# Kernel optimization log

Measured on AMD Instinct MI355X. Metric: run time of the kernel, lower is better.

Reference implementation:

```python
import math
import jax, jax.numpy as jnp
from jax import lax

D_MODEL = 2048
BATCH = 16
SEQ = 2048
DEPTH = 2

A_HEADS = 8
A_HEAD_DIM = 64
A_Q_RANK = 384
A_KV_RANK = 256
IDX_HEADS = 16
IDX_DIM = 64
DSA_TOPK = 256
DSA_Q_BLOCK = 128
SSM_GROUP = 16
SSM_GROUPS = 32
SSM_WIDTH = SSM_GROUP * SSM_GROUPS
SSM_STATE = 64
C_HEADS = 8
C_HEAD_DIM = 64
MOBA_BLOCK = 256
MOBA_TOPK = 3
MOBA_Q_BLOCK = 32
N_BRANCH = 3
BRANCH_WIDTH = 512
D_FF = 256 * math.ceil(8 * D_MODEL / 3 / 256)
CONV_WIDTH = 3
REL_BUCKETS = 32
REL_MAX_DIST = 128
LN_EPS = 1e-5
NEG_INF = -1e30
DEEPNORM_ALPHA = (2 * DEPTH) ** 0.25
DEEPNORM_BETA = (8 * DEPTH) ** -0.25
IN_SPLITS = (A_Q_RANK, A_KV_RANK, IDX_DIM, IDX_HEADS, SSM_WIDTH,
             C_HEADS * C_HEAD_DIM, C_HEADS * C_HEAD_DIM, C_HEADS * C_HEAD_DIM,
             N_BRANCH * D_MODEL)
IN_WIDTH = sum(IN_SPLITS)


F32 = jnp.float32


def _split_points(sizes):
    pts, acc = [], 0
    for s in sizes[:-1]:
        acc += s
        pts.append(acc)
    return pts


def layer_norm(x, g, b):
    xf = x.astype(F32)
    mu = xf.mean(-1, keepdims=True)
    var = jnp.square(xf - mu).mean(-1, keepdims=True)
    return ((xf - mu) * lax.rsqrt(var + LN_EPS) * g.astype(F32) + b.astype(F32)).astype(x.dtype)


def rms_norm(x, g):
    xf = x.astype(F32)
    return (xf * lax.rsqrt(jnp.mean(xf * xf, -1, keepdims=True) + LN_EPS) * g.astype(F32)).astype(x.dtype)


def t5_bucket(dist):
    n = jnp.maximum(dist, 0)
    exact = REL_BUCKETS // 2
    log_ratio = jnp.log(jnp.maximum(n, 1).astype(F32) / exact) / math.log(REL_MAX_DIST / exact)
    large = jnp.minimum(exact + (log_ratio * (REL_BUCKETS - exact)).astype(jnp.int32), REL_BUCKETS - 1)
    return jnp.where(n < exact, n, large)


def to_chunks(a, q):
    return jnp.moveaxis(a.reshape(a.shape[0], a.shape[1] // q, q, *a.shape[2:]), 1, 0)


def from_chunks(a):
    a = jnp.moveaxis(a, 0, 1)
    return a.reshape(a.shape[0], a.shape[1] * a.shape[2], *a.shape[3:])


def dsa_mixer(c_q, c_kv, k_idx, w_idx, w_uq, w_uk, w_uv, w_qidx, bias_tab):
    Bn, T, _ = c_q.shape
    n_top = min(DSA_TOPK, T // 4)
    q = jnp.einsum('btr,rhd->bthd', c_q, w_uq)
    q_lat = jnp.einsum('bthd,chd->bthc', q, w_uk) * A_HEAD_DIM ** -0.5
    q_idx = jnp.einsum('btr,rhd->bthd', c_q, w_qidx) * IDX_DIM ** -0.5
    w_idx = w_idx * IDX_HEADS ** -0.5
    key_pos = jnp.arange(T)

    def attend(args):
        ql, qi, wi, qpos = args
        rel = jax.nn.relu(jnp.einsum('bqhd,bsd->bqhs', qi, k_idx))
        score = jnp.einsum('bqh,bqhs->bqs', wi, rel).astype(F32)
        score = jnp.where(qpos[:, None] >= key_pos[None, :], score, -jnp.inf)
        _, idx = lax.top_k(score, n_top)
        kv = jax.vmap(lambda c, i: c[i])(c_kv, idx)
        dist = qpos[None, :, None] - idx
        logits = (jnp.einsum('bqhc,bqkc->bqhk', ql, kv).astype(F32)
                  + jnp.moveaxis(bias_tab[t5_bucket(dist)].astype(F32), -1, 2))
        logits = jnp.where((dist >= 0)[:, :, None, :], logits, NEG_INF)
        p = jax.nn.softmax(logits, axis=-1).astype(c_kv.dtype)
        return jnp.einsum('bqhk,bqkc->bqhc', p, kv)

    pos = jnp.arange(T).reshape(T // DSA_Q_BLOCK, DSA_Q_BLOCK)
    o_lat = from_chunks(lax.map(attend, (to_chunks(q_lat, DSA_Q_BLOCK), to_chunks(q_idx, DSA_Q_BLOCK),
                                         to_chunks(w_idx, DSA_Q_BLOCK), pos)))
    o = jnp.einsum('bthc,chd->bthd', o_lat, w_uv)
    return o.reshape(Bn, T, A_HEADS * A_HEAD_DIM)


def s5_mixer(u, lam_re, lam_im, log_step, b_re, b_im, c_re, c_im, d_skip, w_glu, b_glu):
    Bn, T, _ = u.shape
    uf = u.astype(F32).reshape(Bn, T, SSM_GROUPS, SSM_GROUP)
    lam = lax.complex(lam_re.astype(F32), lam_im.astype(F32))
    step = jnp.exp(log_step.astype(F32))[:, None]
    lam_bar = jnp.exp(lam * step)
    b_bar = ((lam_bar - 1.0) / lam)[:, :, None] * lax.complex(b_re.astype(F32), b_im.astype(F32))
    bu = jnp.einsum('btgp,gnp->btgn', uf.astype(jnp.complex64), b_bar)
    a = jnp.broadcast_to(lam_bar, (1, T) + lam_bar.shape)

    def combine(l, r):
        return l[0] * r[0], r[0] * l[1] + r[1]

    _, state = lax.associative_scan(combine, (a, bu), axis=1)
    c = lax.complex(c_re.astype(F32), c_im.astype(F32))
    y = jnp.real(jnp.einsum('btgn,gpn->btgp', state, c)) + d_skip.astype(F32).reshape(SSM_GROUPS, SSM_GROUP) * uf
    y = jax.nn.gelu(y.reshape(Bn, T, SSM_WIDTH)).astype(u.dtype)
    return y * jax.nn.sigmoid(y @ w_glu + b_glu)


def moba_mixer(q, k, v, bias_tab):
    Bn, T, H, Dh = q.shape
    n_blk = -(-T // MOBA_BLOCK)
    pad = ((0, 0), (0, n_blk * MOBA_BLOCK - T), (0, 0), (0, 0))
    k_p, v_p = jnp.pad(k, pad), jnp.pad(v, pad)
    k_mean = k_p.astype(F32).reshape(Bn, n_blk, MOBA_BLOCK, H, Dh).mean(2)
    own = jnp.arange(T) // MOBA_BLOCK
    gate = jnp.einsum('bthd,bnhd->bthn', q.astype(F32), k_mean)
    past = jnp.arange(n_blk)[None, :] < own[:, None]
    gate = jnp.where(past[None, :, None, :], gate, -jnp.inf)
    n_sel = min(MOBA_TOPK, n_blk)
    _, sel = lax.top_k(gate, n_sel)
    k_bh = jnp.transpose(k_p.reshape(Bn, n_blk, MOBA_BLOCK, H, Dh), (0, 3, 1, 2, 4))
    v_bh = jnp.transpose(v_p.reshape(Bn, n_blk, MOBA_BLOCK, H, Dh), (0, 3, 1, 2, 4))
    scale = Dh ** -0.5
    tab_t = bias_tab.astype(F32).T
    head_ix = jnp.arange(H)[None, :, None, None, None]
    gather = jax.vmap(jax.vmap(lambda blocks, s: blocks[s]))

    def attend(args):
        qc, selc, start = args
        qpos = start + jnp.arange(MOBA_Q_BLOCK)
        own_blk = start // MOBA_BLOCK
        ob = own_blk * MOBA_BLOCK
        k_own = lax.dynamic_slice_in_dim(k_p, ob, MOBA_BLOCK, axis=1)
        v_own = lax.dynamic_slice_in_dim(v_p, ob, MOBA_BLOCK, axis=1)
        d_own = qpos[:, None] - (ob + jnp.arange(MOBA_BLOCK))[None, :]
        l_own = jnp.einsum('bqhd,bshd->bhqs', qc, k_own).astype(F32) * scale + tab_t[:, t5_bucket(d_own)]
        l_own = jnp.where(d_own >= 0, l_own, NEG_INF)
        sel_bh = jnp.transpose(selc, (0, 2, 1, 3))
        k_sel = gather(k_bh, sel_bh)
        v_sel = gather(v_bh, sel_bh)
        d_sel = qpos[:, None, None] - (sel_bh[..., None] * MOBA_BLOCK + jnp.arange(MOBA_BLOCK))
        l_sel = (jnp.einsum('bqhd,bhqjsd->bhqjs', qc, k_sel).astype(F32) * scale
                 + tab_t[head_ix, t5_bucket(d_sel)])
        l_sel = jnp.where((sel_bh < own_blk)[..., None], l_sel, NEG_INF)
        logits = jnp.concatenate([l_own, l_sel.reshape(Bn, H, MOBA_Q_BLOCK, n_sel * MOBA_BLOCK)], axis=-1)
        p = jax.nn.softmax(logits, axis=-1).astype(v.dtype)
        p_own = p[..., :MOBA_BLOCK]
        p_sel = p[..., MOBA_BLOCK:].reshape(Bn, H, MOBA_Q_BLOCK, n_sel, MOBA_BLOCK)
        return (jnp.einsum('bhqs,bshd->bqhd', p_own, v_own)
                + jnp.einsum('bhqjs,bhqjsd->bqhd', p_sel, v_sel))

    starts = jnp.arange(T // MOBA_Q_BLOCK) * MOBA_Q_BLOCK
    o = from_chunks(lax.map(attend, (to_chunks(q, MOBA_Q_BLOCK), to_chunks(sel, MOBA_Q_BLOCK), starts)))
    return o.reshape(Bn, T, H * Dh)


def mixer_block(x, rel_bias, w_in, cq_gain, ckv_gain, w_uq, w_uk, w_uv, w_qidx,
                lam_re, lam_im, log_step, b_re, b_im, c_re, c_im, d_skip, w_glu, b_glu,
                w_branch, w_out):
    Bn, T, _ = x.shape
    h = jnp.einsum('btd,dn->btn', x, w_in)
    c_q, c_kv, k_idx, w_idx, u, q_c, k_c, v_c, g = jnp.split(h, _split_points(IN_SPLITS), axis=-1)
    o_a = dsa_mixer(rms_norm(c_q, cq_gain), rms_norm(c_kv, ckv_gain), k_idx, w_idx,
                    w_uq, w_uk, w_uv, w_qidx, rel_bias[:, :A_HEADS])
    o_b = s5_mixer(u, lam_re, lam_im, log_step, b_re, b_im, c_re, c_im, d_skip, w_glu, b_glu)
    head_shape = (Bn, T, C_HEADS, C_HEAD_DIM)
    o_c = moba_mixer(q_c.reshape(head_shape), k_c.reshape(head_shape), v_c.reshape(head_shape),
                     rel_bias[:, A_HEADS:])
    o = jnp.stack([o_a, o_b, o_c], axis=2)
    y = jnp.einsum('btnc,ncd->btnd', o, w_branch)
    gate = jax.nn.sigmoid(g.reshape(Bn, T, N_BRANCH, D_MODEL))
    merged = jnp.einsum('btnd,btnd->btd', gate, y)
    return merged @ w_out


def conv_ffn(x, w_up, conv_w, conv_b, w_down):
    T = x.shape[1]
    h = x @ w_up
    hp = jnp.pad(h, ((0, 0), (CONV_WIDTH - 1, 0), (0, 0)))
    h = conv_b + sum(hp[:, j:j + T] * conv_w[j] for j in range(CONV_WIDTH))
    a, val = jnp.split(h, 2, axis=-1)
    return (jax.nn.gelu(a) * val) @ w_down


def setup_inputs(seed: int = 0) -> dict:
    key = jax.random.key(seed)
    ks = iter(jax.random.split(key, 40))

    def nrm(shape, scale):
        return jax.random.normal(next(ks), shape, F32) * scale

    L = DEPTH
    beta = DEEPNORM_BETA
    x = nrm((BATCH, SEQ, D_MODEL), 1.0)
    rel_bias = nrm((REL_BUCKETS, A_HEADS + C_HEADS), 0.2)
    w_in = nrm((L, D_MODEL, IN_WIDTH), D_MODEL ** -0.5)
    cq_gain = 1.0 + nrm((L, A_Q_RANK), 0.01)
    ckv_gain = 1.0 + nrm((L, A_KV_RANK), 0.01)
    w_uq = nrm((L, A_Q_RANK, A_HEADS, A_HEAD_DIM), A_Q_RANK ** -0.5)
    w_uk = nrm((L, A_KV_RANK, A_HEADS, A_HEAD_DIM), A_KV_RANK ** -0.5)
    w_uv = nrm((L, A_KV_RANK, A_HEADS, A_HEAD_DIM), beta * A_KV_RANK ** -0.5)
    w_qidx = nrm((L, A_Q_RANK, IDX_HEADS, IDX_DIM), A_Q_RANK ** -0.5)
    lam_re = -0.5 + nrm((L, SSM_GROUPS, SSM_STATE), 0.01)
    lam_im = math.pi * jnp.arange(SSM_STATE, dtype=F32) + nrm((L, SSM_GROUPS, SSM_STATE), 0.01)
    log_step = jax.random.uniform(next(ks), (L, SSM_GROUPS), F32, math.log(1e-3), math.log(1e-1))
    b_re = nrm((L, SSM_GROUPS, SSM_STATE, SSM_GROUP), (2 * SSM_GROUP) ** -0.5)
    b_im = nrm((L, SSM_GROUPS, SSM_STATE, SSM_GROUP), (2 * SSM_GROUP) ** -0.5)
    c_re = nrm((L, SSM_GROUPS, SSM_GROUP, SSM_STATE), 0.5)
    c_im = nrm((L, SSM_GROUPS, SSM_GROUP, SSM_STATE), 0.5)
    d_skip = nrm((L, SSM_WIDTH), 1.0)
    w_glu = nrm((L, SSM_WIDTH, SSM_WIDTH), SSM_WIDTH ** -0.5)
    b_glu = nrm((L, SSM_WIDTH), 0.01)
# ... rest of the reference not shown
```

## Files before the change

kernel.hip:

```cpp
#include <hip/hip_runtime.h>
#include <hip/hip_cooperative_groups.h>
#include <cstdio>
#include <cstdint>
namespace cg = cooperative_groups;

typedef unsigned short u16;
typedef __attribute__((ext_vector_type(8))) short bf16x8;
typedef __attribute__((ext_vector_type(4))) float f32x4;
typedef __attribute__((ext_vector_type(4))) unsigned int u32x4;
typedef __attribute__((ext_vector_type(2))) unsigned int u32x2;

constexpr int T = 2048, NB = 16, NTOK = NB * T, DM = 2048;
constexpr int INW = 8912, NA = 2768, NAP = 2816;
constexpr int DFF = 5632;
constexpr float ALPHA = 1.41421356237f;
constexpr int SMEM_BYTES = 131072 + 256;
constexpr int NTH = 512;

constexpr size_t MiB = 1048576;
constexpr size_t O_WINHI = 0, O_WINLO = 11 * MiB, O_WG = 22 * MiB, O_WQHI = 46 * MiB, O_WQLO = 47 * MiB + 512 * 1024,
                 O_WUK = 49 * MiB, O_WUVP = 49 * MiB + 512 * 1024, O_WGLU = 50 * MiB, O_WBR = 51 * MiB, O_WOUT = 57 * MiB,
                 O_WUP = 65 * MiB, O_WDOWN = 109 * MiB, O_KTAB = 131 * MiB, O_CM = 132 * MiB, O_BM = 136 * MiB,
                 O_LAML = 140 * MiB, O_BIASD = 140 * MiB + 512 * 1024;
constexpr size_t O_X1 = 144 * MiB;
// ... 253 lines not shown
#pragma unroll
        for (int n = 0; n < 4; ++n) acc[m][n] = mfma16(a[m], b[n], acc[m][n]);
    }
    if (kt + 1 < nk) {
      char* sn = smem + ((kt + 1) & 1) * STAGE;
      la.store(sn);
      lb.store(sn + TILE);
    }
    __syncthreads();
  }
}
__device__ __forceinline__ void zero_acc(f32x4 (&acc)[2][4]) {
#pragma unroll
  for (int m = 0; m < 2; ++m)
#pragma unroll
    for (int n = 0; n < 4; ++n) acc[m][n] = f32x4{0.f, 0.f, 0.f, 0.f};
}
template <class F>
__device__ __forceinline__ void epi_each(f32x4 (&acc)[2][4], F f) {
  const int tid_ = opaque(threadIdx.x);
  const int lane = tid_ & 63, wid = tid_ >> 6, wr = wid >> 1, wc = wid & 1, fr = lane & 15, fq = lane >> 4;
#pragma unroll
  for (int m = 0; m < 2; ++m)
#pragma unroll
    for (int n = 0; n < 4; ++n) f(wr * 32 + m * 16 + fq * 4, wc * 64 + n * 16 + fr, acc[m][n]);
}
struct RowMajor {
  const u16* base;
  size_t ld;
  __device__ __forceinline__ const void* operator()(int row, int kt, int c8) const { return base + (size_t)row * ld + (size_t)kt * 64 + c8 * 8; }
};

template <class RM>
__device__ __forceinline__ void tr_tile(const float* src, int ldsrc, int C, u16* dhi, u16* dlo, int ldd, RM rm, int tr, int tc, float* sm) {
  const int t = opaque(threadIdx.x);
  const int r0 = tr * 64, c0 = tc * 64;
  __syncthreads();
  {
    const int c = t & 63;
#pragma unroll
    for (int i = 0; i < 8; ++i) {
      const int r = (t >> 6) + 8 * i;
      sm[r * 65 + c] = (c0 + c < C) ? src[(size_t)(r0 + r) * ldsrc + c0 + c] : 0.f;
    }
  }
  __syncthreads();
  {
    const int r = t & 63;
#pragma unroll
    for (int i = 0; i < 8; ++i) {
      const int c = (t >> 6) + 8 * i;
      if (c0 + c < C) {
        const int row = rm(c0 + c);
        const float v = sm[r * 65 + c];
        const u16 h = f2bf(v);
        dhi[(size_t)row * ldd + r0 + r] = h;
        if (dlo) dlo[(size_t)row * ldd + r0 + r] = f2bf(v - bf2f(h));
      }
    }
  }
}
struct RmId { __device__ int operator()(int c) const { return c; } };
struct RmIn {
  __device__ int operator()(int c) const {
    if (c < 384) return c;
    if (c < 640) return 512 + (c - 384);
    if (c < 704) return 384 + (c - 640);
    if (c < 720) return 448 + (c - 704);
    if (c < 1232) return 768 + (c - 720);
    if (c < 1744) return 1280 + (c - 1232);
    if (c < 2256) return 1792 + (c - 1744);
    return 2304 + (c - 2256);
  }
};
struct RmUp { __device__ int operator()(int c) const { return c < DFF ? ((c >> 7) * 256 + (c & 127)) : (((c - DFF) >> 7) * 256 + 128 + ((c - DFF) & 127)); } };

__device__ __forceinline__ void s5_pw(float lre, float lim, float step, int e, float& pr, float& pi) {
  const float a = (float)e * step;
  const float mag = __expf(a * lre);
  float rev = a * lim * 0.15915494309189535f;
  rev -= floorf(rev);
  const float ang = rev * 6.283185307179586f;
  pr = mag * __cosf(ang);
  pi = mag * __sinf(ang);
}
__device__ __forceinline__ void s5_bbar(float lre, float lim, float step, float br, float bi, float& or_, float& oi) {
  float pr, pi;
  s5_pw(lre, lim, step, 1, pr, pi);
  const float nr = pr - 1.f, ni = pi;
  const float den = lre * lre + lim * lim;
  const float qr = (nr * lre + ni * lim) / den, qi = (ni * lre - nr * lim) / den;
  or_ = qr * br - qi * bi;
  oi = qr * bi + qi * br;
}

__device__ __forceinline__ void phase_prep(const P& p, int l, char* smem) {
  char* ws = opaque_p(p.ws);
  float* sm = (float*)smem;
  const float* w_in = p.in(2) + (size_t)l * DM * INW;
  const float* w_uq = p.in(5) + (size_t)l * 384 * 512;
  const float* w_qidx = p.in(8) + (size_t)l * 384 * 1024;
  const float* w_glu = p.in(17) + (size_t)l * 512 * 512;
  const float* w_br = p.in(19) + (size_t)l * 3 * 512 * DM;
  const float* w_out = p.in(20) + (size_t)l * DM * DM;
  const float* w_up = p.in(23) + (size_t)l * DM * 2 * DFF;
  const float* w_down = p.in(26) + (size_t)l * DFF * DM;
  const int n1 = 32 * 44, n2 = 32 * 96, n3 = 6 * 8, n4 = 6 * 16, n5 = 8 * 8, n6 = 3 * 8 * 32, n7 = 32 * 32, n8 = 32 * 176, n9 = 88 * 32;
  const int ntot = n1 + n2 + n3 + n4 + n5 + n6 + n7 + n8 + n9;
  for (int it = opaque_s((int)blockIdx.x); it < ntot; it += gridDim.x) {
    int i = it;
    if (i < n1) { tr_tile(w_in, INW, NA, (u16*)(ws + O_WINHI), NOSPLIT ? nullptr : (u16*)(ws + O_WINLO), DM, RmIn(), i / 44, i % 44, sm); continue; }
    i -= n1;
    if (i < n2) { tr_tile(w_in + NA, INW, 6144, (u16*)(ws + O_WG), nullptr, DM, RmId(), i / 96, i % 96, sm); continue; }
    i -= n2;
    if (i < n3) { tr_tile(w_uq, 512, 512, (u16*)(ws + O_WQHI), NOSPLIT ? nullptr : (u16*)(ws + O_WQLO), 384, RmId(), i / 8, i % 8, sm); continue; }
    i -= n3;
    if (i < n4) { tr_tile(w_qidx, 1024, 1024, (u16*)(ws + O_WQHI) + 512 * 384, NOSPLIT ? nullptr : (u16*)(ws + O_WQLO) + 512 * 384, 384, RmId(), i / 16, i % 16, sm); continue; }
    i -= n4;
    if (i < n5) { tr_tile(w_glu, 512, 512, (u16*)(ws + O_WGLU), nullptr, 512, RmId(), i / 8, i % 8, sm); continue; }
    i -= n5;
    if (i < n6) { const int br = i / 256, j = i % 256; tr_tile(w_br + (size_t)br * 512 * DM, DM, DM, (u16*)(ws + O_WBR) + (size_t)br * DM * 512, nullptr, 512, RmId(), j / 32, j % 32, sm); continue; }
    i -= n6;
    if (i < n7) { tr_tile(w_out, DM, DM, (u16*)(ws + O_WOUT), nullptr, DM, RmId(), i / 32, i % 32, sm); continue; }
    i -= n7;
    if (i < n8) { tr_tile(w_up, 2 * DFF, 2 * DFF, (u16*)(ws + O_WUP), nullptr, DM, RmUp(), i / 176, i % 176, sm); continue; }
    i -= n8;
    { tr_tile(w_down, DM, DM, (u16*)(ws + O_WDOWN), nullptr, DFF, RmId(), i / 32, i % 32, sm); }
  }
  const int gtid = opaque_s((int)blockIdx.x) * NTH + opaque(threadIdx.x), gsz = gridDim.x * NTH;
  for (int i = gtid; i < (NAP - NA) * DM; i += gsz) {
    ((u16*)(ws + O_WINHI))[(size_t)464 * DM + i] = 0;
    ((u16*)(ws + O_WINLO))[(size_t)464 * DM + i] = 0;
  }
  const float* w_uk = p.in(6) + (size_t)l * 256 * 512;
  for (int i = gtid; i < 256 * 512; i += gsz) ((u16*)(ws + O_WUK))[i] = f2bf(w_uk[i]);
  const float* w_uv = p.in(7) + (size_t)l * 256 * 512;
  for (int i = gtid; i < 8 * 64 * 256; i += gsz) {
    const int cp = i & 255, d = (i >> 8) & 63, h = i >> 14;
    const int s = cp >> 5, e = cp & 31, quad = e >> 3, j = e & 7;
    const int c = 32 * s + (j < 4 ? quad * 4 + j : 16 + quad * 4 + (j - 4));
    ((u16*)(ws + O_WUVP))[i] = f2bf(w_uv[(size_t)c * 512 + h * 64 + d]);
  }
  for (int i = gtid; i < 512 * 2048; i += gsz) {
    const int n = i >> 11, k = i & 2047, h = n >> 6, d = n & 63, kh = k >> 8, c = k & 255;
    ((u16*)(ws + O_WUVBD))[i] = (kh == h) ? f2bf(w_uv[(size_t)c * 512 + h * 64 + d]) : (u16)0;
  }
  const float* lam_re = p.in(9) + l * 32 * 64;
  const float* lam_im = p.in(10) + l * 32 * 64;
  const float* log_step = p.in(11) + l * 32;
  const float* b_re = p.in(12) + (size_t)l * 32 * 64 * 16;
  const float* b_im = p.in(13) + (size_t)l * 32 * 64 * 16;
  const float* c_re = p.in(14) + (size_t)l * 32 * 16 * 64;
  const float* c_im = p.in(15) + (size_t)l * 32 * 16 * 64;
  for (int i = gtid; i < 32 * 32 * 16; i += gsz) {
    const int po = i & 15, dl = (i >> 4) & 31, g = i >> 9;
    const float step = __expf(log_step[g]);
    float acc16[16];
#pragma unroll
    for (int k = 0; k < 16; ++k) acc16[k] = 0.f;
    for (int n = 0; n < 64; ++n) {
      const float lre = lam_re[g * 64 + n], lim = lam_im[g * 64 + n];
      float pr, pim, qr, qi;
      s5_pw(lre, lim, step, dl, pr, pim);
      s5_bbar(lre, lim, step, 1.f, 0.f, qr, qi);
      const float wr_ = pr * qr - pim * qi, wi_ = pr * qi + pim * qr;
      const float cr = c_re[(g * 16 + po) * 64 + n], ci = c_im[(g * 16 + po) * 64 + n];
      const float er = cr * wr_ - ci * wi_, ei = cr * wi_ + ci * wr_;
      const float4* br4 = (const float4*)(b_re + (g * 64 + n) * 16);
      const float4* bi4 = (const float4*)(b_im + (g * 64 + n) * 16);
#pragma unroll
      for (int k = 0; k < 4; ++k) {
        const float4 br = br4[k], bi = bi4[k];
        acc16[4 * k + 0] += er * br.x - ei * bi.x;
        acc16[4 * k + 1] += er * br.y - ei * bi.y;
        acc16[4 * k + 2] += er * br.z - ei * bi.z;
        acc16[4 * k + 3] += er * br.w - ei * bi.w;
      }
    }
    u16* dst = (u16*)(ws + O_KTAB) + (size_t)i * 16;
#pragma unroll
    for (int k = 0; k < 16; ++k) dst[k] = f2bf(acc16[k]);
  }
  for (int i = gtid; i < 32 * 512 * 128; i += gsz) {
    const int col = i & 127, row = (i >> 7) & 511, g = i >> 16;
    const int n = col & 63, ii = row >> 4, po = row & 15;
    const float step = __expf(log_step[g]);
    float pr, pim;
    s5_pw(lam_re[g * 64 + n], lam_im[g * 64 + n], step, ii + 1, pr, pim);
    const float cr = c_re[(g * 16 + po) * 64 + n], ci = c_im[(g * 16 + po) * 64 + n];
    const float v = (col < 64) ? (cr * pr - ci * pim) : -(cr * pim + ci * pr);
    ((u16*)(ws + O_CM))[i] = f2bf(v);
  }
  for (int i = gtid; i < 32 * 128 * 512; i += gsz) {
    const int k = i & 511, row = (i >> 9) & 127, g = i >> 16;
    const int n = row & 63, j = k >> 4, pi_ = k & 15;
    const float step = __expf(log_step[g]);
    const float lre = lam_re[g * 64 + n], lim = lam_im[g * 64 + n];
    float pr, pim, bbr, bbi;
    s5_pw(lre, lim, step, 31 - j, pr, pim);
    s5_bbar(lre, lim, step, b_re[(g * 64 + n) * 16 + pi_], b_im[(g * 64 + n) * 16 + pi_], bbr, bbi);
    const float v = (row < 64) ? (pr * bbr - pim * bbi) : (pr * bbi + pim * bbr);
    ((u16*)(ws + O_BM))[i] = f2bf(v);
  }
  for (int i = gtid; i < 32 * 64; i += gsz) {
    const int g = i >> 6;
    float pr, pim;
    s5_pw(lam_re[i], lam_im[i], __expf(log_step[g]), 32, pr, pim);
    ((float2*)(ws + O_LAML))[i] = make_float2(pr, pim);
  }
  if (l == 0) {
    const float* rel = p.in(1);
    for (int i = gtid; i < 16 * 2048; i += gsz) {
      const int dist = i & 2047, hh = i >> 11;
      int bk;
      if (dist < 16) bk = dist;
      else {
        bk = 16 + (int)(__log2f((float)dist * 0.0625f) * (16.f / 3.f));
        if (bk > 31) bk = 31;
      }
      ((float*)(ws + O_BIASD))[i] = rel[bk * 16 + hh];
    }
    const float4* x4 = (const float4*)p.in(0);
    for (size_t i = gtid; i < (size_t)NTOK * DM / 4; i += gsz) {
      const float4 v = x4[i];
      const u16 h0 = f2bf(v.x), h1 = f2bf(v.y), h2 = f2bf(v.z), h3 = f2bf(v.w);
      ((uint2*)(ws + O_XH))[i] = make_uint2((uint32_t)h0 | ((uint32_t)h1 << 16), (uint32_t)h2 | ((uint32_t)h3 << 16));
      if (!NOSPLIT) ((uint2*)(ws + O_XL))[i] = make_uint2(pack2(v.x - bf2f(h0), v.y - bf2f(h1)), pack2(v.z - bf2f(h2), v.w - bf2f(h3)));
    }
  }
}

__device__ __forceinline__ void phase_gemm_in(const P& p, char* smem) {
  char* ws = opaque_p(p.ws);
  const int ntiles = 128 * 11;
  for (int it = xcd_first_tile(); it < ntiles; it += gridDim.x) {
    const int mb = it / 44, rem = it - mb * 44, tn = rem >> 2, tm = mb * 4 + (rem & 3);
    Acc256 acc;
    zero256(acc);
    const u16* ah = (const u16*)(ws + O_XH) + (size_t)tm * 256 * DM;
    const u16* al = (const u16*)(ws + O_XL) + (size_t)tm * 256 * DM;
    const u16* bh = (const u16*)(ws + O_WINHI) + (size_t)tn * 256 * DM;
    const u16* bl = (const u16*)(ws + O_WINLO) + (size_t)tn * 256 * DM;
    if (NOSPLIT == 0 && tn < 2) {
      gemm256(acc, al, DM, bh, DM, DM, smem);
      gemm256(acc, ah, DM, bl, DM, DM, smem);
    }
    gemm256(acc, ah, DM, bh, DM, DM, smem);
    const int m0 = tm * 256, n0 = tn * 256;
    epi256(acc, [&](int lr, int lc, f32x4 v) {
      const int col = n0 + lc;
      const int t0 = m0 + lr;
      if (col < 384) {
        float* d = (float*)(ws + O_CQ);
#pragma unroll
        for (int r = 0; r < 4; ++r) d[(size_t)(t0 + r) * 384 + col] = v[r];
      } else if (col < 448) {
        float* d = (float*)(ws + O_KIDX);
#pragma unroll
        for (int r = 0; r < 4; ++r) d[(size_t)(t0 + r) * 64 + col - 384] = v[r];
      } else if (col < 464) {
        float* d = (float*)(ws + O_WIDX);
#pragma unroll
        for (int r = 0; r < 4; ++r) d[(size_t)(t0 + r) * 16 + col - 448] = v[r];
      } else if (col < 512) {
      } else if (col < 768) {
        float* d = (float*)(ws + O_CKV);
#pragma unroll
        for (int r = 0; r < 4; ++r) d[(size_t)(t0 + r) * 256 + col - 512] = v[r];
      } else if (col < 1280) {
        u16* d = (u16*)(ws + O_U);
#pragma unroll
        for (int r = 0; r < 4; ++r) d[(size_t)(t0 + r) * 512 + col - 768] = f2bf(v[r]);
      } else if (col < 1792) {
        float* d = (float*)(ws + O_QC);
#pragma unroll
        for (int r = 0; r < 4; ++r) d[(size_t)(t0 + r) * 512 + col - 1280] = v[r];
      } else if (col < 2304) {
        float* d = (float*)(ws + O_KC);
        u16* d2 = (u16*)(ws + O_KCB);
#pragma unroll
        for (int r = 0; r < 4; ++r) {
          d[(size_t)(t0 + r) * 512 + col - 1792] = v[r];
          d2[(size_t)(t0 + r) * 512 + col - 1792] = f2bf(v[r]);
        }
      } else {
        const int c = col - 2304, h = c >> 6, dd = c & 63, b = t0 >> 11, tt = t0 & 2047;
        u16* d = (u16*)(ws + O_VT) + ((size_t)((b * 8 + h) * 64 + dd)) * T + tt;
        *(uint2*)d = make_uint2(pack2(v[0], v[1]), pack2(v[2], v[3]));
      }
    });
  }
}

struct S5UAddr {
  const u16* base;
  int row0;
  __device__ __forceinline__ const void* operator()(int row, int kt, int c8) const {
    const int rc = row0 + row;
    const int j = kt * 4 + (c8 >> 1), pi0 = (c8 & 1) * 8;
    return base + ((size_t)rc * 32 + j) * 512 + pi0;
  }
};
struct S5ToepAddr {
  const u16* ktab;
  int n0;
  __device__ __forceinline__ const void* operator()(int row, int kt, int c8) const {
    const int n = n0 + row, i = n >> 4, po = n & 15;
    const int j = kt * 4 + (c8 >> 1), pi0 = (c8 & 1) * 8;
    if (j > i) return nullptr;
    return ktab + ((i - j) * 16 + po) * 16 + pi0;
  }
};

__device__ __forceinline__ void phase_p2(const P& p, int l, char* smem) {
  char* ws = opaque_p(p.ws);
  const int tid = opaque(threadIdx.x), lane = tid & 63, wid = tid >> 6;
  const float* cq_gain = p.in(3) + l * 384;
  const float* ckv_gain = p.in(4) + l * 256;
  const int n_tok = NTOK / 64, n_km = 16 * 8 * 8, n_g1 = 32 * 8;
  for (int it = opaque_s((int)blockIdx.x); it < n_tok + n_km + n_g1; it += gridDim.x) {
    if (it < n_tok) {
      const int b = it >> 5, tc = it & 31, t0g = b * T + tc * 64;
      u16* sT = (u16*)smem;
      __syncthreads();
      for (int i = 0; i < 8; ++i) {
        const int tl = wid * 8 + i, t = t0g + tl;
        {
          const float* src = (const float*)(ws + O_CQ) + (size_t)t * 384;
          float v[6], ss = 0.f;
#pragma unroll
          for (int j = 0; j < 6; ++j) { v[j] = src[lane + 64 * j]; ss += v[j] * v[j]; }
          ss = wave_sum(ss);
          const float rs = rsqrtf(ss * (1.f / 384.f) + 1e-5f);
#pragma unroll
// ... 714 lines not shown
  {
    float* bias = (float*)(smem + 52224);
    const float* bsrc = (const float*)(ws + O_BIASD);
    for (int i = opaque(threadIdx.x); i < 8 * 2048; i += NTH) bias[i] = bsrc[i];
  }
  if (G == 256) {
    const int w = opaque_s((int)blockIdx.x), x = w & 7, j = w >> 3;
    for (int r = 0; r < 4; ++r) dsa_item(p, 2 * x + (r >> 1), (r & 1) ? j : 63 - j, smem);
  } else {
    for (int round = 0;; ++round) {
      const int s = snake_slot(round, G);
      if (round * G >= 1024) break;
      if (s < 1024) dsa_item(p, s & 15, 63 - (s >> 4), smem);
    }
  }
  const float* b_glu = p.in(18) + l * 512;
  for (int it = opaque_s((int)blockIdx.x); it < 128 * 2; it += gridDim.x) {
    const int tn = it & 1, tm = it >> 1;
    Acc256 acc;
    zero256(acc);
    gemm256(acc, (const u16*)(ws + O_YACT) + (size_t)tm * 256 * 512, 512, (const u16*)(ws + O_WGLU) + (size_t)tn * 256 * 512, 512, 512, smem);
    epi256(acc, [&](int lr, int lc, f32x4 v) {
      const int col = tn * 256 + lc;
      const float bg = b_glu[col];
#pragma unroll
      for (int r = 0; r < 4; ++r) {
        const size_t t = (size_t)tm * 256 + lr + r;
        const float y = bf2f(((const u16*)(ws + O_YACT))[t * 512 + col]);
        ((u16*)(ws + O_OB))[t * 512 + col] = f2bf(y * sigmoidf_(v[r] + bg));
      }
    });
  }
}


__device__ __forceinline__ void phase_oa(const P& p, char* smem) {
  char* ws = opaque_p(p.ws);
  for (int it = xcd_first_tile(); it < 128 * 2; it += gridDim.x) {
    const int tn = it & 1, tm = it >> 1;
    Acc256 acc;
    zero256(acc);
    gemm256(acc, (const u16*)(ws + O_OLAT) + (size_t)tm * 256 * 2048 + tn * 1024, 2048, (const u16*)(ws + O_WUVBD) + (size_t)tn * 256 * 2048 + tn * 1024, 2048, 1024, smem);
    epi256(acc, [&](int lr, int lc, f32x4 v) {
#pragma unroll
      for (int r = 0; r < 4; ++r) ((u16*)(ws + O_OA))[(size_t)(tm * 256 + lr + r) * 512 + tn * 256 + lc] = f2bf(v[r]);
    });
  }
}

__device__ __forceinline__ void phase_merge(const P& p, char* smem) {
  char* ws = opaque_p(p.ws);
  for (int it = xcd_first_tile(); it < 128 * 8; it += gridDim.x) {
    const int tn = it & 7, tm = it >> 3;
#define MRG_PTRS                                                                                                   \
  const int tid_ = opaque(threadIdx.x);                                                                            \
  uint4* gst = (uint4*)(opaque_p(p.ws) + O_GATE) + (size_t)opaque_s((int)blockIdx.x) * 16 * NTH + tid_;            \
  float4* mst = (float4*)(opaque_p(p.ws) + O_MRG) + (size_t)opaque_s((int)blockIdx.x) * 32 * NTH + tid_;
#pragma unroll 1
    for (int n = 0; n < 3; ++n) {
      {
        Acc256 acc;
        zero256(acc);
        gemm256(acc, (const u16*)(ws + O_XH) + (size_t)tm * 256 * DM, DM, (const u16*)(ws + O_WG) + ((size_t)n * DM + tn * 256) * DM, DM, DM, smem);
        MRG_PTRS
        (void)mst;
#pragma unroll
        for (int a = 0; a < 2; ++a)
#pragma unroll
          for (int b = 0; b < 2; ++b)
#pragma unroll
            for (int m = 0; m < 4; ++m) {
              const f32x4 v0 = acc[a][b][m][0], v1 = acc[a][b][m][1];
              *gst = make_uint4(pack2(sigmoidf_(v0[0]), sigmoidf_(v0[1])), pack2(sigmoidf_(v0[2]), sigmoidf_(v0[3])),
                                pack2(sigmoidf_(v1[0]), sigmoidf_(v1[1])), pack2(sigmoidf_(v1[2]), sigmoidf_(v1[3])));
              gst += NTH;
            }
      }
      {
        Acc256 acc;
        zero256(acc);
        const size_t ooff = (n == 0 ? O_OA : (n == 1 ? O_OB : O_OC));
        gemm256(acc, (const u16*)(ws + ooff) + (size_t)tm * 256 * 512, 512, (const u16*)(ws + O_WBR) + ((size_t)n * DM + tn * 256) * 512, 512, 512, smem);
        const float keep = (n > 0) ? 1.f : 0.f;
        MRG_PTRS
#pragma unroll
        for (int a = 0; a < 2; ++a)
#pragma unroll
          for (int b = 0; b < 2; ++b)
#pragma unroll
            for (int m = 0; m < 4; ++m) {
              const uint4 gg = *gst;
              gst += NTH;
#pragma unroll
              for (int c = 0; c < 2; ++c) {
                const f32x4 v = acc[a][b][m][c];
                const uint32_t g0 = c ? gg.z : gg.x, g1 = c ? gg.w : gg.y;
                float4 pm = make_float4(0.f, 0.f, 0.f, 0.f);
                if (n > 0) pm = *mst;
                pm.x = pm.x * keep + bf2f((u16)(g0 & 0xffff)) * v[0];
                pm.y = pm.y * keep + bf2f((u16)(g0 >> 16)) * v[1];
                pm.z = pm.z * keep + bf2f((u16)(g1 & 0xffff)) * v[2];
                pm.w = pm.w * keep + bf2f((u16)(g1 >> 16)) * v[3];
                *mst = pm;
                mst += NTH;
              }
              __builtin_amdgcn_sched_barrier(0);
            }
      }
    }
    {
      MRG_PTRS
      (void)gst;
      const int lane = tid_ & 63, wid = tid_ >> 6, wr = wid >> 2, wc = wid & 3, fr = lane & 15, fq = lane >> 4;
      u16* dbase = (u16*)(ws + O_MERGED) + (size_t)(tm * 256 + wr * 64 + fq * 4) * DM + tn * 256 + wc * 32 + fr;
#pragma unroll
      for (int a = 0; a < 2; ++a)
#pragma unroll
        for (int b = 0; b < 2; ++b)
#pragma unroll
          for (int m = 0; m < 4; ++m) {
#pragma unroll
            for (int c = 0; c < 2; ++c) {
              const float4 pm = *mst;
              mst += NTH;
              u16* d = dbase + (size_t)(a * 128 + m * 16) * DM + b * 128 + c * 16;
              d[0] = f2bf(pm.x); d[DM] = f2bf(pm.y); d[2 * DM] = f2bf(pm.z); d[3 * DM] = f2bf(pm.w);
            }
            __builtin_amdgcn_sched_barrier(0);
          }
    }
  }
}

__device__ __forceinline__ void phase_wout(const P& p, const float* x, char* smem) {
  char* ws = opaque_p(p.ws);
  float* z = (float*)(ws + O_X1);
  for (int it = xcd_first_tile(); it < 128 * 8; it += gridDim.x) {
    const int tn = it & 7, tm = it >> 3;
    Acc256 acc;
    zero256(acc);
    gemm256(acc, (const u16*)(ws + O_MERGED) + (size_t)tm * 256 * DM, DM, (const u16*)(ws + O_WOUT) + (size_t)tn * 256 * DM, DM, DM, smem);
    epi256(acc, [&](int lr, int lc, f32x4 v) {
#pragma unroll
      for (int r = 0; r < 4; ++r) {
        const size_t o = (size_t)(tm * 256 + lr + r) * DM + tn * 256 + lc;
        z[o] = ALPHA * x[o] + v[r];
      }
    });
  }
}

__device__ __forceinline__ void phase_ln(float* z, const float* g, const float* bta, u16* ohi, u16* olo) {
  const int lane = opaque(threadIdx.x) & 63, wid = opaque(threadIdx.x) >> 6;
  for (int it = opaque_s((int)blockIdx.x); it < NTOK / 8; it += gridDim.x) {
    const size_t rowi = (size_t)it * 8 + wid;
    float4* row = (float4*)(z + rowi * DM);
    float4 v[8];
    float s = 0.f;
#pragma unroll
    for (int i = 0; i < 8; ++i) { v[i] = row[lane + 64 * i]; s += v[i].x + v[i].y + v[i].z + v[i].w; }
    s = wave_sum(s);
    const float mu = s * (1.f / DM);
    float q = 0.f;
#pragma unroll
    for (int i = 0; i < 8; ++i) {
      v[i].x -= mu; v[i].y -= mu; v[i].z -= mu; v[i].w -= mu;
      q += v[i].x * v[i].x + v[i].y * v[i].y + v[i].z * v[i].z + v[i].w * v[i].w;
    }
    q = wave_sum(q);
    const float rs = rsqrtf(q * (1.f / DM) + 1e-5f);
#pragma unroll
    for (int i = 0; i < 8; ++i) {
      const float4 gg = ((const float4*)g)[lane + 64 * i], bb = ((const float4*)bta)[lane + 64 * i];
      float4 o;
      o.x = v[i].x * rs * gg.x + bb.x; o.y = v[i].y * rs * gg.y + bb.y;
      o.z = v[i].z * rs * gg.z + bb.z; o.w = v[i].w * rs * gg.w + bb.w;
      row[lane + 64 * i] = o;
      const u16 h0 = f2bf(o.x), h1 = f2bf(o.y), h2 = f2bf(o.z), h3 = f2bf(o.w);
      if (ohi) ((uint2*)(ohi + rowi * DM))[lane + 64 * i] = make_uint2((uint32_t)h0 | ((uint32_t)h1 << 16), (uint32_t)h2 | ((uint32_t)h3 << 16));
      if (olo) ((uint2*)(olo + rowi * DM))[lane + 64 * i] = make_uint2(pack2(o.x - bf2f(h0), o.y - bf2f(h1)), pack2(o.z - bf2f(h2), o.w - bf2f(h3)));
    }
  }
}

__device__ __forceinline__ void phase_up(const P& p, int l, char* smem) {
  char* ws = opaque_p(p.ws);
  const float* cw = p.in(24) + (size_t)l * 3 * 2 * DFF;
  const float* cb = p.in(25) + (size_t)l * 2 * DFF;
  u16* hA = (u16*)smem;
  u16* hV = (u16*)(smem + 65536);
  const int tid = opaque(threadIdx.x);
  for (int it = xcd_first_tile(); it < 33 * 176; it += gridDim.x) {
    const int mb = it / 176, rem = it - mb * 176, tn = rem >> 2, mt = mb * 4 + (rem & 3);
    if (mt >= 130) continue;
    const long tfirst = (long)mt * 254 - 2;
    Acc256 acc;
    zero256(acc);
    gemm256(acc, (const u16*)(ws + O_X1B) + tfirst * DM, DM, (const u16*)(ws + O_WUP) + (size_t)tn * 256 * DM, DM, DM, smem);
    __syncthreads();
    {
      const int lane = tid & 63, wid = tid >> 6, wr = wid >> 2, wc = wid & 3, fr = lane & 15, fq = lane >> 4;
      LAS u16* bA = (LAS u16*)(LAS unsigned char*)smem + opaque((wr * 64 + fq * 4) * 128 + wc * 32 + fr);
#pragma unroll
      for (int a = 0; a < 2; ++a)
#pragma unroll
        for (int m = 0; m < 4; ++m) {
#pragma unroll
          for (int c = 0; c < 2; ++c) {
#pragma unroll
            for (int r = 0; r < 4; ++r) {
              bA[(a * 128 + m * 16 + r) * 128 + c * 16] = f2bf(acc[a][0][m][c][r]);
              bA[32768 + (a * 128 + m * 16 + r) * 128 + c * 16] = f2bf(acc[a][1][m][c][r]);
            }
          }
          __builtin_amdgcn_sched_barrier(0);
        }
    }
    __syncthreads();
    {
      typedef __attribute__((ext_vector_type(2))) float f2;
      const int c = (tid & 63) * 2, rg = tid >> 6;
      const int ca = tn * 128 + c, cv = DFF + ca;
      const f2 wa0 = *(const f2*)(cw + ca), wa1 = *(const f2*)(cw + 2 * DFF + ca), wa2 = *(const f2*)(cw + 4 * DFF + ca), ba = *(const f2*)(cb + ca);
      const f2 wv0 = *(const f2*)(cw + cv), wv1 = *(const f2*)(cw + 2 * DFF + cv), wv2 = *(const f2*)(cw + 4 * DFF + cv), bv = *(const f2*)(cb + cv);
      const int i0 = (rg == 0) ? 2 : rg * 32, i1 = rg * 32 + 32;
      auto ld2 = [&](const u16* base, int row) -> f2 {
        const uint32_t w = *(const uint32_t*)(base + row * 128 + c);
        f2 r;
        r.x = __uint_as_float(w << 16);
        r.y = __uint_as_float(w & 0xffff0000u);
        return r;
      };
      f2 a2 = ld2(hA, i0 - 2), a1 = ld2(hA, i0 - 1), v2 = ld2(hV, i0 - 2), v1 = ld2(hV, i0 - 1);
      u16* dst = (u16*)(ws + O_ACT) + ca;
      for (int i = i0; i < i1; ++i) {
        const f2 a0 = ld2(hA, i), v0 = ld2(hV, i);
        const long t = tfirst + i;
        if (t < NTOK) {
          const int tt = (int)(t & 2047);
          const float k2 = (tt >= 2) ? 1.f : 0.f, k1 = (tt >= 1) ? 1.f : 0.f;
          const f2 ha = ba + (wa0 * a2) * k2 + (wa1 * a1) * k1 + wa2 * a0;
          const f2 hv = bv + (wv0 * v2) * k2 + (wv1 * v1) * k1 + wv2 * v0;
          const f2 u = (ha + ha * ha * ha * 0.044715f) * (2.f * 0.7978845608028654f);
          f2 gl;
          gl.x = ha.x / (1.f + __expf(-u.x));
          gl.y = ha.y / (1.f + __expf(-u.y));
          const f2 o = gl * hv;
          *(uint32_t*)(dst + (size_t)t * DFF) = pack2(o.x, o.y);
        }
        a2 = a1; a1 = a0; v2 = v1; v1 = v0;
      }
    }
  }
}

__device__ __forceinline__ void phase_down(const P& p, char* smem) {
  char* ws = opaque_p(p.ws);
  const float* x1 = (const float*)(ws + O_X1);
  float* z = p.out;
  for (int it = xcd_first_tile(); it < 128 * 8; it += gridDim.x) {
    const int tn = it & 7, tm = it >> 3;
    Acc256 acc;
    zero256(acc);
    gemm256(acc, (const u16*)(ws + O_ACT) + (size_t)tm * 256 * DFF, DFF, (const u16*)(ws + O_WDOWN) + (size_t)tn * 256 * DFF, DFF, DFF, smem);
    epi256(acc, [&](int lr, int lc, f32x4 v) {
#pragma unroll
      for (int r = 0; r < 4; ++r) {
        const size_t o = (size_t)(tm * 256 + lr + r) * DM + tn * 256 + lc;
        z[o] = ALPHA * x1[o] + v[r];
      }
    });
  }
}


constexpr size_t O_BAR = 1020 * MiB;
#define XB_TMO 128
#define XB_XCNT(j) (256 + 64 * (j))
#define XB_XSUB(j) (1280 + 64 * (j))
#define XB_XGEN(j) (2304 + 64 * (j))
#define XB_TOP 3328
#define XB_TOPGEN 3392
#define XCD_BAR_WORDS 3456
#define XB_SPIN_CAP (1u << 22)
__device__ __forceinline__ unsigned xb_ld(unsigned* p) { return __hip_atomic_load(p, __ATOMIC_RELAXED, __HIP_MEMORY_SCOPE_AGENT); }
__device__ __forceinline__ unsigned xb_add(unsigned* p, unsigned v) { return __hip_atomic_fetch_add(p, v, __ATOMIC_RELAXED, __HIP_MEMORY_SCOPE_AGENT); }
__device__ __forceinline__ unsigned xb_xcc_id() { return (unsigned)__builtin_amdgcn_s_getreg((3 << 11) | 20) & 0xFu; }
#define XB_SPIN(cond, bar)                                                               \
  do {                                                                                   \
    unsigned _sp = 0;                                                                    \
    while (cond) {                                                                       \
      __builtin_amdgcn_s_sleep(1);                                                       \
      if ((++_sp & 255u) == 0u) {                                                        \
        if (xb_ld(&(bar)[XB_TMO])) break;                                                \
        if (_sp > XB_SPIN_CAP) { atomicAdd(&(bar)[XB_TMO], 1u); break; }                 \
      }                                                                                  \
    }                                                                                    \
  } while (0)
__device__ __forceinline__ void xcd_barrier_complete(unsigned* bar, unsigned x, unsigned& nloc, unsigned& nx) {
  const unsigned G = gridDim.x;
  unsigned sum, cnt, mine, sp = 0u;
  for (;;) {
    sum = 0u; cnt = 0u; mine = 0u;
#pragma unroll
    for (unsigned j = 0; j < 16; ++j) {
      const unsigned c = xb_ld(&bar[XB_XCNT(j)]);
      sum += c;
      cnt += (c > 0u) ? 1u : 0u;
      mine = (j == x) ? c : mine;
    }
    if (sum == G) break;
    __builtin_amdgcn_s_sleep(1);
    if ((++sp & 255u) == 0u) {
      if (xb_ld(&bar[XB_TMO])) break;
      if (sp > XB_SPIN_CAP) { atomicAdd(&bar[XB_TMO], 1u); break; }
    }
  }
  nloc = mine > 0u ? mine : 1u;
  nx = cnt > 0u ? cnt : 1u;
}
__device__ __forceinline__ void xcd_barrier(char* ws_, volatile LAS unsigned* st) {
  asm volatile("s_waitcnt vmcnt(0)" ::: "memory");
  __syncthreads();
  if (threadIdx.x == 0) {
    unsigned* bar = (unsigned*)(opaque_p(ws_) + O_BAR);
    const unsigned x = xb_xcc_id();
    __builtin_amdgcn_s_waitcnt(0);
    unsigned nloc = st[0], nx = st[1];
    if (nloc == 0u) {
      xcd_barrier_complete(bar, x, nloc, nx);
      st[0] = nloc;
      st[1] = nx;
    }
// ... 92 lines not shown
```

Measured before the change: 13.49 ms.

## Process two rows per wave in layernorm, drop lo-part output, restructure kernel table

The layernorm phase now has each wave normalise two rows at once, interleaving their loads and reductions to raise memory-level parallelism. It also stops writing the bf16 low-residual output, cutting write traffic. The S5 kernel-table setup is reorganised to one thread per output element, applying b inside the discretisation instead of factoring it out. That setup change shifts numerics and parallelism in a setup phase, and dropping the lo output assumes no consumer needs it.

```diff
diff --git a/kernel.hip b/kernel.hip
--- a/kernel.hip
+++ b/kernel.hip
@@ -429,34 +429,19 @@
   const float* b_im = p.in(13) + (size_t)l * 32 * 64 * 16;
   const float* c_re = p.in(14) + (size_t)l * 32 * 16 * 64;
   const float* c_im = p.in(15) + (size_t)l * 32 * 16 * 64;
-  for (int i = gtid; i < 32 * 32 * 16; i += gsz) {
-    const int po = i & 15, dl = (i >> 4) & 31, g = i >> 9;
+  for (int i = gtid; i < 32 * 32 * 256; i += gsz) {
+    const int pi_ = i & 15, po = (i >> 4) & 15, dl = (i >> 8) & 31, g = i >> 13;
     const float step = __expf(log_step[g]);
-    float acc16[16];
-#pragma unroll
-    for (int k = 0; k < 16; ++k) acc16[k] = 0.f;
+    float s = 0.f;
     for (int n = 0; n < 64; ++n) {
       const float lre = lam_re[g * 64 + n], lim = lam_im[g * 64 + n];
-      float pr, pim, qr, qi;
+      float pr, pim, bbr, bbi;
       s5_pw(lre, lim, step, dl, pr, pim);
-      s5_bbar(lre, lim, step, 1.f, 0.f, qr, qi);
-      const float wr_ = pr * qr - pim * qi, wi_ = pr * qi + pim * qr;
-      const float cr = c_re[(g * 16 + po) * 64 + n], ci = c_im[(g * 16 + po) * 64 + n];
-      const float er = cr * wr_ - ci * wi_, ei = cr * wi_ + ci * wr_;
-      const float4* br4 = (const float4*)(b_re + (g * 64 + n) * 16);
-      const float4* bi4 = (const float4*)(b_im + (g * 64 + n) * 16);
-#pragma unroll
-      for (int k = 0; k < 4; ++k) {
-        const float4 br = br4[k], bi = bi4[k];
-        acc16[4 * k + 0] += er * br.x - ei * bi.x;
-        acc16[4 * k + 1] += er * br.y - ei * bi.y;
-        acc16[4 * k + 2] += er * br.z - ei * bi.z;
-        acc16[4 * k + 3] += er * br.w - ei * bi.w;
-      }
-    }
-    u16* dst = (u16*)(ws + O_KTAB) + (size_t)i * 16;
-#pragma unroll
-    for (int k = 0; k < 16; ++k) dst[k] = f2bf(acc16[k]);
+      s5_bbar(lre, lim, step, b_re[(g * 64 + n) * 16 + pi_], b_im[(g * 64 + n) * 16 + pi_], bbr, bbi);
+      const float wr_ = pr * bbr - pim * bbi, wi_ = pr * bbi + pim * bbr;
+      s += c_re[(g * 16 + po) * 64 + n] * wr_ - c_im[(g * 16 + po) * 64 + n] * wi_;
+    }
+    ((u16*)(ws + O_KTAB))[i] = f2bf(s);
   }
   for (int i = gtid; i < 32 * 512 * 128; i += gsz) {
     const int col = i & 127, row = (i >> 7) & 511, g = i >> 16;
@@ -1477,33 +1462,45 @@
 
 __device__ __forceinline__ void phase_ln(float* z, const float* g, const float* bta, u16* ohi, u16* olo) {
   const int lane = opaque(threadIdx.x) & 63, wid = opaque(threadIdx.x) >> 6;
-  for (int it = opaque_s((int)blockIdx.x); it < NTOK / 8; it += gridDim.x) {
-    const size_t rowi = (size_t)it * 8 + wid;
-    float4* row = (float4*)(z + rowi * DM);
-    float4 v[8];
-    float s = 0.f;
-#pragma unroll
-    for (int i = 0; i < 8; ++i) { v[i] = row[lane + 64 * i]; s += v[i].x + v[i].y + v[i].z + v[i].w; }
-    s = wave_sum(s);
-    const float mu = s * (1.f / DM);
-    float q = 0.f;
+  (void)olo;
+  for (int it = opaque_s((int)blockIdx.x); it < NTOK / 16; it += gridDim.x) {
+    const size_t r0 = (size_t)it * 16 + wid * 2;
+    float4* rowa = (float4*)(z + r0 * DM);
+    float4* rowb = (float4*)(z + (r0 + 1) * DM);
+    float4 va[8], vb[8];
+    float sa = 0.f, sb = 0.f;
+#pragma unroll
+    for (int i = 0; i < 8; ++i) { va[i] = rowa[lane + 64 * i]; vb[i] = rowb[lane + 64 * i]; }
+#pragma unroll
+    for (int i = 0; i < 8; ++i) { sa += va[i].x + va[i].y + va[i].z + va[i].w; sb += vb[i].x + vb[i].y + vb[i].z + vb[i].w; }
+    sa = wave_sum(sa);
+    sb = wave_sum(sb);
+    const float mua = sa * (1.f / DM), mub = sb * (1.f / DM);
+    float qa = 0.f, qb = 0.f;
 #pragma unroll
     for (int i = 0; i < 8; ++i) {
-      v[i].x -= mu; v[i].y -= mu; v[i].z -= mu; v[i].w -= mu;
-      q += v[i].x * v[i].x + v[i].y * v[i].y + v[i].z * v[i].z + v[i].w * v[i].w;
-    }
-    q = wave_sum(q);
-    const float rs = rsqrtf(q * (1.f / DM) + 1e-5f);
+      va[i].x -= mua; va[i].y -= mua; va[i].z -= mua; va[i].w -= mua;
+      vb[i].x -= mub; vb[i].y -= mub; vb[i].z -= mub; vb[i].w -= mub;
+      qa += va[i].x * va[i].x + va[i].y * va[i].y + va[i].z * va[i].z + va[i].w * va[i].w;
+      qb += vb[i].x * vb[i].x + vb[i].y * vb[i].y + vb[i].z * vb[i].z + vb[i].w * vb[i].w;
+    }
+    qa = wave_sum(qa);
+    qb = wave_sum(qb);
+    const float rsa = rsqrtf(qa * (1.f / DM) + 1e-5f), rsb = rsqrtf(qb * (1.f / DM) + 1e-5f);
 #pragma unroll
     for (int i = 0; i < 8; ++i) {
       const float4 gg = ((const float4*)g)[lane + 64 * i], bb = ((const float4*)bta)[lane + 64 * i];
-      float4 o;
-      o.x = v[i].x * rs * gg.x + bb.x; o.y = v[i].y * rs * gg.y + bb.y;
-      o.z = v[i].z * rs * gg.z + bb.z; o.w = v[i].w * rs * gg.w + bb.w;
-      row[lane + 64 * i] = o;
-      const u16 h0 = f2bf(o.x), h1 = f2bf(o.y), h2 = f2bf(o.z), h3 = f2bf(o.w);
-      if (ohi) ((uint2*)(ohi + rowi * DM))[lane + 64 * i] = make_uint2((uint32_t)h0 | ((uint32_t)h1 << 16), (uint32_t)h2 | ((uint32_t)h3 << 16));
-      if (olo) ((uint2*)(olo + rowi * DM))[lane + 64 * i] = make_uint2(pack2(o.x - bf2f(h0), o.y - bf2f(h1)), pack2(o.z - bf2f(h2), o.w - bf2f(h3)));
+      float4 oa, ob;
+      oa.x = va[i].x * rsa * gg.x + bb.x; oa.y = va[i].y * rsa * gg.y + bb.y;
+      oa.z = va[i].z * rsa * gg.z + bb.z; oa.w = va[i].w * rsa * gg.w + bb.w;
+      ob.x = vb[i].x * rsb * gg.x + bb.x; ob.y = vb[i].y * rsb * gg.y + bb.y;
+      ob.z = vb[i].z * rsb * gg.z + bb.z; ob.w = vb[i].w * rsb * gg.w + bb.w;
+      rowa[lane + 64 * i] = oa;
+      rowb[lane + 64 * i] = ob;
+      if (ohi) {
+        ((uint2*)(ohi + r0 * DM))[lane + 64 * i] = make_uint2(pack2(oa.x, oa.y), pack2(oa.z, oa.w));
+        ((uint2*)(ohi + (r0 + 1) * DM))[lane + 64 * i] = make_uint2(pack2(ob.x, ob.y), pack2(ob.z, ob.w));
+      }
     }
   }
 }
```

Measured after the change: 13.39 ms. No clear change (-0.7%).
